# Performance work log

Hardware: AMD Instinct MI355X
Metric: run time of the kernel (lower is better)

Reference implementation:

```python
"""Hybrid decoder block: parallel RWKV-7 time mixing and sliding-window GQA with sinks + ALiBi,
merged by per-channel sigmoid gates (Griffin-style), followed by a causal-conv gated FFN.
Every sub-layer is pre-RMSNorm'd and adaLN-modulated (shift/scale/gate) by a per-sequence vector c.

Inputs:  x (BATCH, SEQ, D_MODEL) float32, c (BATCH, D_MODEL) float32, per-layer parameters stacked on a
         leading DEPTH axis, final_g (D_MODEL,).
Output:  (BATCH, SEQ, D_MODEL).
"""
import jax, jax.numpy as jnp
from jax import lax

D_MODEL = 1024
BATCH = 16
SEQ = 2048
DEPTH = 1

RWKV_HEADS = 8
RWKV_HEAD_DIM = 64
RWKV_DIM = RWKV_HEADS * RWKV_HEAD_DIM
DECAY_LORA = 64
AAA_LORA = 64
GATE_LORA = 128
GN_EPS = 64e-5
RWKV_COLS = 3 * RWKV_DIM + DECAY_LORA + AAA_LORA + GATE_LORA
RWKV_SPLITS = (RWKV_DIM, 2 * RWKV_DIM, 3 * RWKV_DIM, 3 * RWKV_DIM + DECAY_LORA,
               3 * RWKV_DIM + DECAY_LORA + AAA_LORA)

ATTN_HEADS = 8
ATTN_KV_HEADS = 2
ATTN_HEAD_DIM = 64
ATTN_GROUP = ATTN_HEADS // ATTN_KV_HEADS
ATTN_DIM = ATTN_HEADS * ATTN_HEAD_DIM
KV_DIM = ATTN_KV_HEADS * ATTN_HEAD_DIM
ATTN_COLS = ATTN_DIM + 2 * KV_DIM
ATTN_SPLITS = (ATTN_DIM, ATTN_DIM + KV_DIM)
WINDOW = 128
BLOCK = 128

IN_COLS = RWKV_COLS + ATTN_COLS + 2 * D_MODEL
IN_SPLITS = (RWKV_COLS, RWKV_COLS + ATTN_COLS, RWKV_COLS + ATTN_COLS + D_MODEL)

D_FF = 2816
CONV_WIDTH = 3
RMS_EPS = 1e-6


def rms_norm(x, gain):
    xf = x.astype(jnp.float32)
    y = xf * lax.rsqrt(jnp.mean(xf * xf, axis=-1, keepdims=True) + RMS_EPS)
    return (y * gain.astype(jnp.float32)).astype(x.dtype)


def token_shift(t):
    return jnp.pad(t, ((0, 0), (1, 0), (0, 0)))[:, :-1]


def rwkv7_scan(r, decay, k, v, a, b):
    """RWKV-7 generalised delta rule. Inputs (B, S, H, N); state (B, H, N_v, N_k).
    S_t = S_{t-1} diag(decay_t) + (S_{t-1} a_t) b_t^T + v_t k_t^T ;  y_t = S_t r_t"""
    bsz, _, heads, n = r.shape

    def step(state, inp):
        r_t, w_t, k_t, v_t, a_t, b_t = inp
        sa = jnp.einsum('bhvk,bhk->bhv', state, a_t)
        state = (state * w_t[:, :, None, :] + sa[..., None] * b_t[:, :, None, :]
                 + v_t[..., None] * k_t[:, :, None, :])
        y = jnp.einsum('bhvk,bhk->bhv', state, r_t)
        return state, y

    xs = tuple(jnp.swapaxes(t, 0, 1).astype(jnp.float32) for t in (r, decay, k, v, a, b))
    s0 = jnp.zeros((bsz, heads, n, n), jnp.float32)
    _, ys = lax.scan(step, s0, xs)
    return jnp.swapaxes(ys, 0, 1).astype(r.dtype)


def rwkv7_branch(feat, mu, w0, w_up, a0, a_up, g_up, k_k, k_a, r_k, gn_w, gn_b):
    """feat: (B, S, RWKV_COLS) columns of the combined projection owned by this branch."""
    bsz, seq, _ = feat.shape
    hs = (bsz, seq, RWKV_HEADS, RWKV_HEAD_DIM)
    f = feat + (token_shift(feat) - feat) * mu
    r, k, v, w_lo, a_lo, g_lo = jnp.split(f, RWKV_SPLITS, axis=-1)
    w = -jax.nn.softplus(-(w0 + jnp.tanh(w_lo) @ w_up)) - 0.5
    decay = jnp.exp(-jnp.exp(w.astype(jnp.float32)))
    a = jax.nn.sigmoid(a0 + a_lo @ a_up)
    g = jax.nn.sigmoid(g_lo) @ g_up
    kk = (k * k_k).reshape(hs).astype(jnp.float32)
    kk = (kk / jnp.maximum(jnp.sqrt(jnp.sum(kk * kk, -1, keepdims=True)), 1e-12)).astype(k.dtype)
    k = k * (1.0 + (a - 1.0) * k_a)
    a_h = a.reshape(hs)
    r_h, k_h, v_h = r.reshape(hs), k.reshape(hs), v.reshape(hs)
    y = rwkv7_scan(r_h, decay.reshape(hs), k_h, v_h, -kk, kk * a_h)
    yf = y.astype(jnp.float32)
    mean = jnp.mean(yf, -1, keepdims=True)
    var = jnp.mean(jnp.square(yf - mean), -1, keepdims=True)
    y = ((yf - mean) * lax.rsqrt(var + GN_EPS)).astype(feat.dtype)
    y = y * gn_w.reshape(RWKV_HEADS, RWKV_HEAD_DIM) + gn_b.reshape(RWKV_HEADS, RWKV_HEAD_DIM)
    y = y + jnp.sum(r_h * k_h * r_k, -1, keepdims=True) * v_h
    return y.reshape(bsz, seq, RWKV_DIM) * g


def swa_sink_attention(q, k, v, sinks):
    """Causal sliding-window GQA with ALiBi and per-head sink logits, in banded 128-blocks.
    q (B, S, H, hd); k, v (B, S, KVH, hd); sinks (H,). Returns (B, S, ATTN_DIM)."""
    bsz, seq = q.shape[:2]
    nblk = seq // BLOCK
    qb = q.reshape(bsz, nblk, BLOCK, ATTN_KV_HEADS, ATTN_GROUP, ATTN_HEAD_DIM).transpose(1, 0, 2, 3, 4, 5)

    def band(t):
        tp = jnp.pad(t, ((0, 0), (BLOCK, 0), (0, 0), (0, 0)))
        tp = tp.reshape(bsz, nblk + 1, BLOCK, ATTN_KV_HEADS, ATTN_HEAD_DIM)
        return jnp.concatenate([tp[:, :-1], tp[:, 1:]], axis=2).transpose(1, 0, 2, 3, 4)

    kb, vb = band(k), band(v)
    qi = jnp.arange(BLOCK)[:, None]
    sj = jnp.arange(2 * BLOCK)[None, :]
    dist = qi + BLOCK - sj
    in_window = (dist >= 0) & (dist < WINDOW)
    slopes = 2.0 ** (-8.0 * jnp.arange(1, ATTN_HEADS + 1, dtype=jnp.float32) / ATTN_HEADS)
    alibi = -slopes.reshape(ATTN_KV_HEADS, ATTN_GROUP)[:, :, None, None] * dist.astype(jnp.float32)
    sink = sinks.astype(jnp.float32).reshape(ATTN_KV_HEADS, ATTN_GROUP)[None, :, :, None, None]
    scale = ATTN_HEAD_DIM ** -0.5

    def one_block(args):
        blk, q_blk, k_blk, v_blk = args
        s = jnp.einsum('bqkgd,bskd->bkgqs', q_blk, k_blk).astype(jnp.float32) * scale + alibi
        valid = in_window & (blk * BLOCK + sj - BLOCK >= 0)
        s = jnp.where(valid, s, -jnp.inf)
        m = jnp.maximum(jnp.max(s, -1, keepdims=True), sink)
        p = jnp.exp(s - m)
        p = p / (jnp.sum(p, -1, keepdims=True) + jnp.exp(sink - m))
        return jnp.einsum('bkgqs,bskd->bqkgd', p.astype(v_blk.dtype), v_blk)

    out = lax.map(one_block, (jnp.arange(nblk), qb, kb, vb))
    return out.transpose(1, 0, 2, 3, 4, 5).reshape(bsz, seq, ATTN_DIM)


def conv_gated_ffn(u, w_up, conv_w, conv_b, w_down):
    gate, val = jnp.split(u @ w_up, 2, axis=-1)
    gate = lax.conv_general_dilated(gate, conv_w[:, None, :], window_strides=(1,),
                                    padding=[(CONV_WIDTH - 1, 0)],
                                    dimension_numbers=('NWC', 'WIO', 'NWC'),
                                    feature_group_count=D_FF) + conv_b
    return (jax.nn.silu(gate) * val) @ w_down


def setup_inputs(seed: int = 0) -> dict:
    key = jax.random.key(seed)
    ks = jax.random.split(key, 32)
    f32 = jnp.float32
    L = DEPTH

    def nrm(k, shape, s):
        return jax.random.normal(k, shape, f32) * s

    return {
        "x": nrm(ks[0], (BATCH, SEQ, D_MODEL), 1.0),
        "c": nrm(ks[1], (BATCH, D_MODEL), 1.0),
        "ada_w": nrm(ks[2], (L, D_MODEL, 6 * D_MODEL), 0.5 * D_MODEL ** -0.5),
        "ada_b": nrm(ks[3], (L, 6 * D_MODEL), 0.01),
        "norm1_g": 1.0 + nrm(ks[4], (L, D_MODEL), 0.01),
        "w_in": nrm(ks[5], (L, D_MODEL, IN_COLS), D_MODEL ** -0.5),
        "rwkv_mu": jax.random.uniform(ks[6], (L, RWKV_COLS), f32),
        "rwkv_w0": jax.random.uniform(ks[7], (L, RWKV_DIM), f32, -4.0, 0.0),
        "rwkv_w_up": nrm(ks[8], (L, DECAY_LORA, RWKV_DIM), 0.5 * DECAY_LORA ** -0.5),
        "rwkv_a0": nrm(ks[9], (L, RWKV_DIM), 0.1),
        "rwkv_a_up": nrm(ks[10], (L, AAA_LORA, RWKV_DIM), 0.5 * AAA_LORA ** -0.5),
        "rwkv_g_up": nrm(ks[11], (L, GATE_LORA, RWKV_DIM), GATE_LORA ** -0.5),
        "rwkv_k_k": 0.85 + nrm(ks[12], (L, RWKV_DIM), 0.02),
        "rwkv_k_a": 1.0 + nrm(ks[13], (L, RWKV_DIM), 0.02),
        "rwkv_r_k": nrm(ks[14], (L, RWKV_HEADS, RWKV_HEAD_DIM), 0.1),
        "rwkv_gn_w": 1.0 + nrm(ks[15], (L, RWKV_DIM), 0.01),
        "rwkv_gn_b": nrm(ks[16], (L, RWKV_DIM), 0.01),
        "attn_sinks": nrm(ks[17], (L, ATTN_HEADS), 1.0),
        "w_branch_a": nrm(ks[18], (L, RWKV_DIM, D_MODEL), RWKV_DIM ** -0.5),
        "w_branch_b": nrm(ks[19], (L, ATTN_DIM, D_MODEL), ATTN_DIM ** -0.5),
        "w_out": nrm(ks[20], (L, D_MODEL, D_MODEL), D_MODEL ** -0.5),
        "norm2_g": 1.0 + nrm(ks[21], (L, D_MODEL), 0.01),
        "ffn_w_up": nrm(ks[22], (L, D_MODEL, 2 * D_FF), D_MODEL ** -0.5),
        "ffn_conv_w": nrm(ks[23], (L, CONV_WIDTH, D_FF), CONV_WIDTH ** -0.5),
        "ffn_conv_b": nrm(ks[24], (L, D_FF), 0.01),
        "ffn_w_down": nrm(ks[25], (L, D_FF, D_MODEL), D_FF ** -0.5),
        "final_g": 1.0 + nrm(ks[26], (D_MODEL,), 0.01),
    }


def reference(x, c, ada_w, ada_b, norm1_g, w_in, rwkv_mu, rwkv_w0, rwkv_w_up, rwkv_a0, rwkv_a_up,
              rwkv_g_up, rwkv_k_k, rwkv_k_a, rwkv_r_k, rwkv_gn_w, rwkv_gn_b, attn_sinks, w_branch_a,
              w_branch_b, w_out, norm2_g, ffn_w_up, ffn_conv_w, ffn_conv_b, ffn_w_down, final_g):
    bsz, seq, _ = x.shape
    h = x
    c_act = jax.nn.silu(c)
    for l in range(DEPTH):
        mod = (c_act @ ada_w[l] + ada_b[l])[:, None, :]
        sh1, sc1, g1, sh2, sc2, g2 = jnp.split(mod, 6, axis=-1)

        u = rms_norm(h, norm1_g[l]) * (1.0 + sc1) + sh1
        proj = u @ w_in[l]
        f_rwkv, f_attn, gate_a, gate_b = jnp.split(proj, IN_SPLITS, axis=-1)

        y_a = rwkv7_branch(f_rwkv, rwkv_mu[l], rwkv_w0[l], rwkv_w_up[l], rwkv_a0[l], rwkv_a_up[l],
                           rwkv_g_up[l], rwkv_k_k[l], rwkv_k_a[l], rwkv_r_k[l], rwkv_gn_w[l],
                           rwkv_gn_b[l])

        q, k, v = jnp.split(f_attn, ATTN_SPLITS, axis=-1)
        y_b = swa_sink_attention(q.reshape(bsz, seq, ATTN_HEADS, ATTN_HEAD_DIM),
                                 k.reshape(bsz, seq, ATTN_KV_HEADS, ATTN_HEAD_DIM),
                                 v.reshape(bsz, seq, ATTN_KV_HEADS, ATTN_HEAD_DIM),
                                 attn_sinks[l])

        merged = (jax.nn.sigmoid(gate_a) * (y_a @ w_branch_a[l])
                  + jax.nn.sigmoid(gate_b) * (y_b @ w_branch_b[l]))
        h = h + g1 * (merged @ w_out[l])

        u2 = rms_norm(h, norm2_g[l]) * (1.0 + sc2) + sh2
        h = h + g2 * conv_gated_ffn(u2, ffn_w_up[l], ffn_conv_w[l], ffn_conv_b[l], ffn_w_down[l])
    return rms_norm(h, final_g)
```

## Files before the change

kernel.hip:

```cpp
#include <hip/hip_runtime.h>
#include <hip/hip_cooperative_groups.h>
#include <cstdio>
#include <cstdint>
namespace cg = cooperative_groups;
namespace pg8 {
#define PG8_LAS __attribute__((address_space(3)))
typedef unsigned short bf16_t;
typedef short bf16x8 __attribute__((ext_vector_type(8)));
typedef float f32x4 __attribute__((ext_vector_type(4)));
typedef unsigned u32x4 __attribute__((ext_vector_type(4)));
constexpr int BM = 256, BK = 64, HALF = 128, HTB = HALF * BK * 2  , STAGE_BYTES = 8 * HTB, NXCD = 8, WGM = 8;

__host__ __device__ __forceinline__ int lds_byte(int r, int c) { const int st = (r >> 4) * 2 + (c >> 5), rr = r & 15, cc = c & 31, ob = rr * 64 + cc * 2; return st * 1024 + (ob ^ (((ob >> 9) & 1) << 5)); }
__host__ __device__ __forceinline__ void stage_rc(int b, int& R, int& C) { const int st = b / 1024, sb = b % 1024, swz = sb ^ (((sb >> 9) & 1) << 5); R = (st >> 1) * 16 + swz / 64; C = (st & 1) * 32 + (swz % 64) / 2; }
__host__ __device__ __forceinline__ int perm32(int rho) { const int n = rho >> 4, i = rho & 15; return 8 * (i >> 2) + 4 * n + (i & 3); }

struct Unit { int pm, pn; };
struct Gemm { const bf16_t* A; const bf16_t* Bt; int M, N, K, lda; };

struct StaticOrder {
    int nM, nN, nwg, G, c;
    __host__ __device__ void init(int M, int N, int G_, int c_) { nM = M / BM; nN = N / BM; nwg = nM * nN; G = G_; c = c_; }
    __host__ __device__ bool next(int i, Unit& u) const {
        const long L = (long)i * G + c; if (L >= nwg) return false;
// ... 200 lines not shown
#pragma unroll
                            for (int i = 0; i < 4; ++i) {
                                r0[i] = __builtin_amdgcn_exp2f(-0.87503877f * sigmoid_fast(b0[i] + v0[i]));
                                r1[i] = __builtin_amdgcn_exp2f(-0.87503877f * sigmoid_fast(b1[i] + v1[i]));
                            }
                            float* d = of + (size_t)row * RW + col; *(f32x4*)d = r0; *(f32x4*)(d + 4) = r1;
                        } else if (u.pn < 4) {
                            const int c = col - 512;
                            const f32x4 b0 = *(const f32x4*)(p1 + c), b1 = *(const f32x4*)(p1 + c + 4);
#pragma unroll
                            for (int i = 0; i < 4; ++i) { v0[i] = sigmoid_fast(v0[i] + b0[i]); v1[i] = sigmoid_fast(v1[i] + b1[i]); }
                            u32x4 w; w.x = pk2(v0[0], v0[1]); w.y = pk2(v0[2], v0[3]); w.z = pk2(v1[0], v1[1]); w.w = pk2(v1[2], v1[3]);
                            *(u32x4*)(o0 + (size_t)row * RW + c) = w;
                        } else {
                            const int c = col - 1024;
                            u32x4 w; w.x = pk2(v0[0], v0[1]); w.y = pk2(v0[2], v0[3]); w.z = pk2(v1[0], v1[1]); w.w = pk2(v1[2], v1[3]);
                            *(u32x4*)(o1 + (size_t)row * RW + c) = w;
                        }
                    } else if constexpr (MODE == EP_BA || MODE == EP_BB) {
                        const u32x4 gt = *(const u32x4*)(q0 + (size_t)row * 2048 + (MODE == EP_BB ? 1024 : 0) + col);
                        v0[0] *= bflo(gt.x); v0[1] *= bfhi(gt.x); v0[2] *= bflo(gt.y); v0[3] *= bfhi(gt.y);
                        v1[0] *= bflo(gt.z); v1[1] *= bfhi(gt.z); v1[2] *= bflo(gt.w); v1[3] *= bfhi(gt.w);
                        if constexpr (MODE == EP_BB) {
                            const u32x4 t = *(const u32x4*)(o1 + (size_t)row * DM + col);
                            v0[0] += bflo(t.x); v0[1] += bfhi(t.x); v0[2] += bflo(t.y); v0[3] += bfhi(t.y);
                            v1[0] += bflo(t.z); v1[1] += bfhi(t.z); v1[2] += bflo(t.w); v1[3] += bfhi(t.w);
                        }
                        u32x4 w; w.x = pk2(v0[0], v0[1]); w.y = pk2(v0[2], v0[3]); w.z = pk2(v1[0], v1[1]); w.w = pk2(v1[2], v1[3]);
                        *(u32x4*)(o0 + (size_t)row * DM + col) = w;
                    } else if constexpr (MODE == EP_WO || MODE == EP_DOWN) {
                        const int b = row >> 11;
                        const float* gp = mod + b * 6144 + (MODE == EP_WO ? 2048 : 5120) + col;
                        const f32x4 g0 = *(const f32x4*)gp, g1 = *(const f32x4*)(gp + 4);
                        const float* xp = p0 + (size_t)row * DM + col;
                        const f32x4 x0 = *(const f32x4*)xp, x1 = *(const f32x4*)(xp + 4);
                        float* d = of + (size_t)row * DM + col;
                        *(f32x4*)d = x0 + g0 * v0; *(f32x4*)(d + 4) = x1 + g1 * v1;
                    } else if constexpr (MODE == EP_UP) {
                        u32x4 w; w.x = pk2(v0[0], v0[1]); w.y = pk2(v0[2], v0[3]); w.z = pk2(v1[0], v1[1]); w.w = pk2(v1[2], v1[3]);
                        *(u32x4*)(o0 + (size_t)row * (2 * DFF) + col) = w;
                    }
                    __builtin_amdgcn_sched_barrier(0);
                }
            }
    }
};


struct EpiUp {
    static constexpr bool PERM = true, AFTER_DRAIN = false, MIDK = false;
    bf16* act; float* fixg; float* fixv; float* tailg; const float* cw; const float* cb; LAS float* X;
    template <int CTRL> static __device__ __forceinline__ f32x4 rot(f32x4 v) { return (f32x4){dppf<CTRL>(v.x), dppf<CTRL>(v.y), dppf<CTRL>(v.z), dppf<CTRL>(v.w)}; }
    static __device__ __forceinline__ f32x4 sel(bool c, f32x4 a, f32x4 b) { return (f32x4){c ? a.x : b.x, c ? a.y : b.y, c ? a.z : b.z, c ? a.w : b.w}; }
    static __device__ __forceinline__ f32x4 nsilu(f32x4 zp) {
        f32x4 y;
#pragma unroll
        for (int i = 0; i < 4; ++i) y[i] = zp[i] * __builtin_amdgcn_rcpf(1.0f + __builtin_amdgcn_exp2f(zp[i]));
        return y;
    }
    static __device__ __forceinline__ f32x4 siluv(f32x4 z) { return (f32x4){z.x * sigmoid_fast(z.x), z.y * sigmoid_fast(z.y), z.z * sigmoid_fast(z.z), z.w * sigmoid_fast(z.w)}; }
    __device__ __forceinline__ void operator()(const f32x4 (&acc)[2][2][4][2], const pg8::Unit& u, int wr, int wc, int fr, int fq) const {
        asm volatile("" : "+v"(fr), "+v"(fq));
        const int chl = wc * 32 + 8 * fq, ch = u.pn * 128 + chl;
        if (fr >= 14) {
#pragma unroll
            for (int ai = 0; ai < 2; ++ai) { LAS float* x = X + ((ai * 2 + wr) * 2 + (fr - 14)) * 128 + chl; *(LAS f32x4*)x = acc[ai][0][3][0]; *(LAS f32x4*)(x + 4) = acc[ai][0][3][1]; }
        }
        asm volatile("s_waitcnt lgkmcnt(0)\n\ts_barrier" ::: "memory");
        constexpr float NL2E = -1.4426950408889634f;
        const f32x4 w0a = *(const f32x4*)(cw + ch) * NL2E, w0b = *(const f32x4*)(cw + ch + 4) * NL2E, w1a = *(const f32x4*)(cw + DFF + ch) * NL2E, w1b = *(const f32x4*)(cw + DFF + ch + 4) * NL2E;
        const f32x4 w2a = *(const f32x4*)(cw + 2 * DFF + ch) * NL2E, w2b = *(const f32x4*)(cw + 2 * DFF + ch + 4) * NL2E, ba = *(const f32x4*)(cb + ch) * NL2E, bb = *(const f32x4*)(cb + ch + 4) * NL2E;
        const bool seq_start = (u.pm & 7) == 0;
#pragma unroll
        for (int ai = 0; ai < 2; ++ai) {
            const int grp = ai * 2 + wr;
            f32x4 p1a = (f32x4){0.f, 0.f, 0.f, 0.f}, p1b = p1a, p2a = p1a, p2b = p1a;
            if (grp > 0) {
                const LAS float* x = X + ((grp - 1) * 2) * 128 + chl;
                const f32x4 x14a = *(const LAS f32x4*)x, x14b = *(const LAS f32x4*)(x + 4), x15a = *(const LAS f32x4*)(x + 128), x15b = *(const LAS f32x4*)(x + 132);
                p1a = x15a; p1b = x15b; p2a = sel(fr == 0, x14a, x15a); p2b = sel(fr == 0, x14b, x15b);
            }
#pragma unroll
            for (int m = 0; m < 4; ++m) {
                const f32x4 g0a = acc[ai][0][m][0], g0b = acc[ai][0][m][1], va = acc[ai][1][m][0], vb = acc[ai][1][m][1];
                const f32x4 c1a = rot<0x121>(g0a), c1b = rot<0x121>(g0b), c2a = rot<0x122>(g0a), c2b = rot<0x122>(g0b);
                const f32x4 g1a = sel(fr >= 1, c1a, p1a), g1b = sel(fr >= 1, c1b, p1b), g2a = sel(fr >= 2, c2a, p2a), g2b = sel(fr >= 2, c2b, p2b);
                const f32x4 za = w0a * g2a + w1a * g1a + w2a * g0a + ba, zb = w0b * g2b + w1b * g1b + w2b * g0b + bb;
                const f32x4 oa = nsilu(za) * va, ob = nsilu(zb) * vb;
                const int rl = ai * 128 + wr * 64 + m * 16 + fr;
                if (grp == 0 && m == 0 && fr < 2 && !seq_start) {
                    float* fg = fixg + (size_t)(u.pm * 2 + fr) * DFF + ch; float* fv = fixv + (size_t)(u.pm * 2 + fr) * DFF + ch;
                    *(f32x4*)fg = g0a; *(f32x4*)(fg + 4) = g0b; *(f32x4*)fv = va; *(f32x4*)(fv + 4) = vb;
                } else {
                    u32x4 w; w.x = pk2(oa.x, oa.y); w.y = pk2(oa.z, oa.w); w.z = pk2(ob.x, ob.y); w.w = pk2(ob.z, ob.w);
                    *(u32x4*)(act + (size_t)(u.pm * 256 + rl) * DFF + ch) = w;
                }
                p1a = c1a; p1b = c1b; p2a = c2a; p2b = c2b;
                __builtin_amdgcn_sched_barrier(0);
            }
        }
        if (wr == 1 && fr >= 14) { float* tg = tailg + (size_t)(u.pm * 2 + (fr - 14)) * DFF + ch; *(f32x4*)tg = acc[1][0][3][0]; *(f32x4*)(tg + 4) = acc[1][0][3][1]; }
    }
};


__device__ __forceinline__ float xrow16_sum(float x) {
    auto s = __builtin_amdgcn_permlane16_swap(__float_as_uint(x), __float_as_uint(x), false, false);
    x = __uint_as_float(s[0]) + __uint_as_float(s[1]);
    auto t = __builtin_amdgcn_permlane32_swap(__float_as_uint(x), __float_as_uint(x), false, false);
    return __uint_as_float(t[0]) + __uint_as_float(t[1]);
}
template <bool FINAL> struct EpiNorm {
    static constexpr bool PERM = true, AFTER_DRAIN = false, MIDK = false;
    const float* base; float* outf; bf16* outb; const float* mod; const float* gain; float* slots; unsigned* cnt; LAS float* T; bf16* hb;
    __device__ __forceinline__ void operator()(f32x4 (&acc)[2][2][4][2], const pg8::Unit& u, int wr, int wc, int fr, int fq) const {
        asm volatile("" : "+v"(fr), "+v"(fq));
        const int wid = wr * 4 + wc, lane = fq * 16 + fr;
        const int b = (u.pm * 256) >> 11;
        const float* mrow = mod + b * 6144;
        constexpr int GOFF = FINAL ? 5120 : 2048;
        unsigned tw = (unsigned)(unsigned long)(T + (wr * 64 + fr) * 4 + wc), ts = (unsigned)(unsigned long)(T + 1024 + wr * 64 + fr);
        asm volatile("" : "+v"(tw), "+v"(ts));
        const int colb = u.pn * 256 + wc * 32 + 8 * fq;
        f32x4 Gv[2][2];
#pragma unroll
        for (int bj = 0; bj < 2; ++bj) { Gv[bj][0] = *(const f32x4*)(mrow + GOFF + colb + 128 * bj); Gv[bj][1] = *(const f32x4*)(mrow + GOFF + colb + 128 * bj + 4); }
        const size_t roff = ((size_t)u.pm * 256 + wr * 64 + fr) * DM + colb;
        const float* bp = base + roff;
        const bf16* hp = hb + roff;
        f32x4 Xv[2][2][2]; u32x4 Hq[2][2];
#pragma unroll
        for (int bj = 0; bj < 2; ++bj) {
            if constexpr (FINAL) Hq[0][bj] = *(const u32x4*)(hp + 128 * bj);
            else { Xv[0][bj][0] = *(const f32x4*)(bp + 128 * bj); Xv[0][bj][1] = *(const f32x4*)(bp + 128 * bj + 4); }
        }
#pragma unroll
        for (int it = 0; it < 8; ++it) {
            const int ai = it >> 2, m = it & 3;
            if (it + 1 < 8) { const size_t no = (size_t)(((it + 1) >> 2) * 128 + ((it + 1) & 3) * 16) * DM;
#pragma unroll
                for (int bj = 0; bj < 2; ++bj) {
// ... 142 lines not shown
            for (int ai = 0; ai < 2; ++ai)
#pragma unroll
                for (int bj = 0; bj < 2; ++bj) { LAS float* x = X + (ai * 2 + wr) * 256 + bj * 128 + wc * 32 + 8 * fq; *(LAS f32x4*)x = acc[ai][bj][3][0]; *(LAS f32x4*)(x + 4) = acc[ai][bj][3][1]; }
        }
        asm volatile("s_waitcnt lgkmcnt(0)\n\ts_barrier" ::: "memory");
        const bool seq_start = (u.pm & 7) == 0;
#pragma unroll
        for (int bj = 0; bj < 2; ++bj) {
            const int chl = bj * 128 + wc * 32 + 8 * fq, cgrp = chl >> 6;
            const f32x4 m0 = *(const f32x4*)(mu + 1536 + chl), m1 = *(const f32x4*)(mu + 1536 + chl + 4);
#pragma unroll
            for (int ai = 0; ai < 2; ++ai) {
                const int grp = ai * 2 + wr;
                f32x4 p1a = (f32x4){0.f, 0.f, 0.f, 0.f}, p1b = p1a;
                if (grp > 0) { const LAS float* x = X + (grp - 1) * 256 + chl; p1a = *(const LAS f32x4*)x; p1b = *(const LAS f32x4*)(x + 4); }
#pragma unroll
                for (int m = 0; m < 4; ++m) {
                    const f32x4 ca = acc[ai][bj][m][0], cb = acc[ai][bj][m][1];
                    const f32x4 c1a = EpiUp::rot<0x121>(ca), c1b = EpiUp::rot<0x121>(cb);
                    const f32x4 pa = EpiUp::sel(fr >= 1, c1a, p1a), pb = EpiUp::sel(fr >= 1, c1b, p1b);
                    const f32x4 fa = ca + (pa - ca) * m0, fb = cb + (pb - cb) * m1;
                    const int rl = ai * 128 + wr * 64 + m * 16 + fr;
                    if (grp == 0 && m == 0 && fr == 0 && !seq_start) {
                        float* fx = fixl + (size_t)u.pm * 256 + chl; *(f32x4*)fx = ca; *(f32x4*)(fx + 4) = cb;
                    } else {
                        const f32x4 ya = act4(fa, cgrp), yb = act4(fb, cgrp);
                        u32x4 w; w.x = pk2(ya.x, ya.y); w.y = pk2(ya.z, ya.w); w.z = pk2(yb.x, yb.y); w.w = pk2(yb.z, yb.w);
                        *(u32x4*)(la + ((size_t)u.pm * 256 + rl) * 256 + chl) = w;
                    }
                    p1a = c1a; p1b = c1b;
                    __builtin_amdgcn_sched_barrier(0);
                }
            }
            if (wr == 1 && fr == 15) { float* tx = taill + (size_t)u.pm * 256 + chl; *(f32x4*)tx = acc[1][bj][3][0]; *(f32x4*)(tx + 4) = acc[1][bj][3][1]; }
        }
    }
};

template <int REMAP_UP = 0> __device__ __forceinline__ void p0_transpose_item(const float* W, int K, int N, bf16* WT, LAS float* scr, int item, int lane, int ldo = 0, int koff = 0) {
    if (ldo == 0) ldo = K;
    const int nblk = N / 32, kb = item / nblk, nb = item % nblk, k0 = 64 * kb, n0 = 32 * nb;
    int r0 = n0;
    if constexpr (REMAP_UP == 1) r0 = n0 < DFF ? 256 * (n0 / 128) + (n0 % 128) : 256 * ((n0 - DFF) / 128) + 128 + ((n0 - DFF) % 128);
    if constexpr (REMAP_UP == 2) { if (n0 >= 2560) { const int j = n0 - 2560; r0 = j < 1024 ? 2560 + 256 * (j / 128) + (j % 128) : 2560 + 256 * ((j - 1024) / 128) + 128 + ((j - 1024) % 128); } }
    float wv[32];
#pragma unroll
    for (int i = 0; i < 32; ++i) { const int kk = 2 * i + (lane >> 5); wv[i] = W[(size_t)(k0 + kk) * N + n0 + (lane & 31)]; }
#pragma unroll
    for (int i = 0; i < 32; ++i) { const int kk = 2 * i + (lane >> 5); scr[kk * 33 + (lane & 31)] = wv[i]; }
    asm volatile("s_waitcnt lgkmcnt(0)" ::: "memory");
    const int c = lane & 7;
#pragma unroll
    for (int j = 0; j < 4; ++j) { const int n = (lane >> 3) + 8 * j; const LAS float* s = scr + (8 * c) * 33 + n;
        const float wsc = (REMAP_UP == 2 && n0 >= 2560) ? -1.4426950408889634f : (REMAP_UP == 1 && n0 >= DFF) ? -0.6931471805599453f : 1.0f;
        u32x4 o; o.x = pk2(s[0 * 33] * wsc, s[1 * 33] * wsc); o.y = pk2(s[2 * 33] * wsc, s[3 * 33] * wsc); o.z = pk2(s[4 * 33] * wsc, s[5 * 33] * wsc); o.w = pk2(s[6 * 33] * wsc, s[7 * 33] * wsc);
        *(u32x4*)(WT + (size_t)(r0 + n) * ldo + koff + k0 + 8 * c) = o; }
    asm volatile("s_waitcnt lgkmcnt(0)" ::: "memory");
}

__device__ __forceinline__ void norm_mod_rows(const float* src, const float* gain, const float* mod, int shoff, int scoff, bf16* dst, int gw, int ngw, int lane) {
    constexpr int SPAN = 16;
    for (int m0 = gw * SPAN; m0 < M; m0 += ngw * SPAN) {
        const int b = m0 >> 11;
        f32x4 gs[4], sh[4];
#pragma unroll
        for (int j = 0; j < 4; ++j) {
            const f32x4 g = ((const f32x4*)gain)[64 * j + lane];
            const f32x4 sc = ((const f32x4*)(mod + b * 6144 + scoff))[64 * j + lane];
            sh[j] = ((const f32x4*)(mod + b * 6144 + shoff))[64 * j + lane];
            gs[j] = g * (sc + 1.0f);
        }
        f32x4 v[4], nv[4];
        { const f32x4* xr = (const f32x4*)(src + (size_t)m0 * DM) + lane;
#pragma unroll
          for (int j = 0; j < 4; ++j) v[j] = xr[64 * j]; }
#pragma unroll 1
        for (int i = 0; i < SPAN; ++i) {
            const int m = m0 + i;
            if (i + 1 < SPAN) { const f32x4* xr = (const f32x4*)(src + (size_t)(m + 1) * DM) + lane;
#pragma unroll
                for (int j = 0; j < 4; ++j) nv[j] = xr[64 * j]; }
            float s = 0.f;
#pragma unroll
            for (int j = 0; j < 4; ++j) s += (v[j].x * v[j].x + v[j].y * v[j].y) + (v[j].z * v[j].z + v[j].w * v[j].w);
            const float rstd = rsqrtf(wave_sum(s) * (1.f / DM) + 1e-6f);
            u32x2* o8 = (u32x2*)(dst + (size_t)m * DM) + lane;
#pragma unroll
            for (int j = 0; j < 4; ++j) {
                const f32x4 o = (v[j] * rstd) * gs[j] + sh[j];
                u32x2 w; w.x = pk2(o.x, o.y); w.y = pk2(o.z, o.w); o8[64 * j] = w;
            }
#pragma unroll
            for (int j = 0; j < 4; ++j) v[j] = nv[j];
        }
    }
}

constexpr int KPITCH = 72, VPITCH = 260;
__device__ __forceinline__ void attn_phase(LAS unsigned char* lds, const bf16* PQKV, bf16* Y2, const float* sinks, int bid, int G, int tid) {
    const int lane = tid & 63, wid = tid >> 6, r32 = lane & 31, hi = lane >> 5;
    LAS bf16* Kl = (LAS bf16*)lds;
    LAS bf16* Vt = (LAS bf16*)(lds + 256 * KPITCH * 2);
    for (int unit = bid; unit < NB * 16 * 2; unit += G) {
        const int kvh = unit & 1, blk = (unit >> 1) & 15, b = unit >> 5;
        __syncthreads();
        {
            const int key = tid >> 1, half = tid & 1;
            const int tpos = blk * 128 - 128 + key;
            u32x4 kv[4], vv[4];
// ... 310 lines not shown
    __syncthreads();
    const XcdBarrier xbar = xcd_barrier_post((unsigned*)(a.ws + WS_CTL), MISC);
    const int G = gridDim.x, bid = blockIdx.x, NGW = G * NWAVES, GT = G * NTHR;
#define PHASE_IDS int tid = threadIdx.x; asm volatile("" : "+v"(tid)); const int lane = tid & 63, wave = __builtin_amdgcn_readfirstlane(tid >> 6); \
    const int gw = bid * NWAVES + wave, gtid = bid * NTHR + tid; (void)lane; (void)gw; (void)gtid;
typedef __attribute__((address_space(1))) unsigned char* GASP;
#define WSL unsigned long long wsl_ = (unsigned long long)a.ws; asm volatile("" : "+s"(wsl_)); const GASP wsl = (GASP)wsl_;
#define MOD ((float*)(__attribute__((address_space(1))) float*)(wsl + WS_MOD))
#define WIN_T ((bf16*)(__attribute__((address_space(1))) bf16*)(wsl + WS_WIN))
#define WLORA_T ((bf16*)(__attribute__((address_space(1))) bf16*)(wsl + WS_WLORA))
#define WA_T ((bf16*)(__attribute__((address_space(1))) bf16*)(wsl + WS_WA))
#define WB_T ((bf16*)(__attribute__((address_space(1))) bf16*)(wsl + WS_WB))
#define WOUT_T ((bf16*)(__attribute__((address_space(1))) bf16*)(wsl + WS_WOUT))
#define WUP_T ((bf16*)(__attribute__((address_space(1))) bf16*)(wsl + WS_WUP))
#define WDN_T ((bf16*)(__attribute__((address_space(1))) bf16*)(wsl + WS_WDN))
#define U ((bf16*)(__attribute__((address_space(1))) bf16*)(wsl + WS_U))
#define Y2 U
#define PG ((bf16*)(__attribute__((address_space(1))) bf16*)(wsl + WS_PG))
#define PR ((bf16*)(__attribute__((address_space(1))) bf16*)(wsl + WS_PR))
#define MERGED PR
#define PQKV ((bf16*)(__attribute__((address_space(1))) bf16*)(wsl + WS_PQKV))
#define GB ((bf16*)(__attribute__((address_space(1))) bf16*)(wsl + WS_G))
#define FIXL ((float*)(__attribute__((address_space(1))) float*)(wsl + WS_FIXL))
#define TAILL ((float*)(__attribute__((address_space(1))) float*)(wsl + WS_TAILL))
#define LA ((bf16*)(__attribute__((address_space(1))) bf16*)(wsl + WS_LA))
#define TMP ((bf16*)(__attribute__((address_space(1))) bf16*)(wsl + WS_TMP))
#define ASIG ((bf16*)(__attribute__((address_space(1))) bf16*)(wsl + WS_ASIG))
#define ACT ((bf16*)(__attribute__((address_space(1))) bf16*)(wsl + WS_ACT))
#define FIXG ((float*)(__attribute__((address_space(1))) float*)(wsl + WS_FIXG))
#define FIXV ((float*)(__attribute__((address_space(1))) float*)(wsl + WS_FIXV))
#define TAILG ((float*)(__attribute__((address_space(1))) float*)(wsl + WS_TAILG))
#define SLOT1 ((float*)(__attribute__((address_space(1))) float*)(wsl + WS_SLOT1))
#define SLOT2 ((float*)(__attribute__((address_space(1))) float*)(wsl + WS_SLOT2))
#define CNT1 ((unsigned*)(__attribute__((address_space(1))) unsigned*)(wsl + WS_CTL + 32768))
#define CNT2 ((unsigned*)(__attribute__((address_space(1))) unsigned*)(wsl + WS_CTL + 65536))
#define BON ((float*)(__attribute__((address_space(1))) float*)(wsl + WS_LA))
#define H1B ((bf16*)(__attribute__((address_space(1))) bf16*)(wsl + WS_H1B))
#define FV PQKV
#define DEC (a.out)
#define YS ((bf16*)(a.out + (size_t)M * RW))
    const int lo = a.ph_lo < 0 ? 0 : a.ph_lo, hi = a.ph_hi;
    const bool cg_seams = a.ph_lo < 0;
#ifndef ONLY
#define ONLY -1
#endif
#define IN(k) ((ONLY < 0 || ONLY == (k)) && lo <= (k) && (k) < hi)
#define SEAM(k) do { if (IN(k) && IN((k) + 1)) { if (cg_seams) grid.sync(); else xcd_barrier(xbar); } } while (0)

    if (IN(0)) { WSL
        PHASE_IDS
        LAS float* scr = (LAS float*)(lds + wave * 16384);
        constexpr int I_IN = 16 * 144, I_A = 8 * 32, I_O = 16 * 32, I_UP = 16 * 176, I_DN = 44 * 32;
        constexpr int NITEMS = I_IN + 2 * I_A + I_O + I_UP + I_DN;
        for (int it = gw; it < NITEMS; it += NGW) {
            int r = it;
            if (r < I_IN) { p0_transpose_item<2>(a.in[I_WIN], 1024, IN_COLS, WIN_T, scr, r, lane); continue; } r -= I_IN;
            if (r < I_A) { p0_transpose_item(a.in[I_WBA], 512, 1024, WA_T, scr, r, lane, 1024, 0); continue; } r -= I_A;
            if (r < I_A) { p0_transpose_item(a.in[I_WBB], 512, 1024, WA_T, scr, r, lane, 1024, 512); continue; } r -= I_A;
            if (r < I_O) { p0_transpose_item(a.in[I_WOUT], 1024, 1024, WOUT_T, scr, r, lane); continue; } r -= I_O;
            if (r < I_UP) { p0_transpose_item<1>(a.in[I_FUP], 1024, 2 * DFF, WUP_T, scr, r, lane); continue; } r -= I_UP;
            p0_transpose_item(a.in[I_FDN], DFF, 1024, WDN_T, scr, r, lane);
        }
        for (int idx = gtid; idx < 1536 * 256; idx += GT) {
            const int n = idx >> 8, k = idx & 255; float v = 0.f;
            if (n < 512) { if (k < 64) v = a.in[I_WUP][k * 512 + n]; }
            else if (n < 1024) { if (k >= 64 && k < 128) v = a.in[I_AUP][(k - 64) * 512 + (n - 512)]; }
            else { if (k >= 128) v = a.in[I_GUP][(k - 128) * 512 + (n - 1024)]; }
            WLORA_T[idx] = (bf16)(pk2(v, 0.f) & 0xffffu);
        }
        __syncthreads();
        if (bid < 96) {
            LAS float* cact = (LAS float*)lds;
            LAS float* part = (LAS float*)(lds + 65536);
            for (int i = tid; i < NB * DM; i += NTHR) { const int b = i >> 10, k = i & 1023; const float c = a.in[I_C][i]; cact[k * 16 + b] = c / (1.0f + __expf(-c)); }
            __syncthreads();
            const int col = 64 * bid + lane;
            float acc[16];
#pragma unroll
            for (int b = 0; b < 16; ++b) acc[b] = 0.f;
            for (int k = 128 * wave; k < 128 * wave + 128; ++k) {
                const float wv = a.in[I_ADAW][(size_t)k * 6144 + col];
                const LAS f32x4* cp = (const LAS f32x4*)(cact + k * 16);
#pragma unroll
                for (int q = 0; q < 4; ++q) { const f32x4 cv = cp[q]; acc[4 * q] += cv.x * wv; acc[4 * q + 1] += cv.y * wv; acc[4 * q + 2] += cv.z * wv; acc[4 * q + 3] += cv.w * wv; }
            }
#pragma unroll
            for (int b = 0; b < 16; ++b) part[(wave * 16 + b) * 64 + lane] = acc[b];
            __syncthreads();
            for (int i = tid; i < 16 * 64; i += NTHR) {
                const int b = i >> 6, l = i & 63; float s = a.in[I_ADAB][64 * bid + l];
#pragma unroll
                for (int w = 0; w < 8; ++w) s += part[(w * 16 + b) * 64 + l];
                MOD[b * 6144 + 64 * bid + l] = s;
            }
        }
    }
    SEAM(0);
    if (IN(1)) { WSL PHASE_IDS norm_mod_rows(a.in[I_X], a.in[I_N1G], MOD, 0, 1024, U, gw, NGW, lane); }
    SEAM(1);
    if (IN(2)) { WSL
        pg8::Gemm g{U, WIN_T, M, IN_COLS, DM, DM}; pg8::StaticOrder S; S.init(M, IN_COLS, G, bid);
        EpiProj E{Epi<EP_PROJ>{PR, PQKV, PG, nullptr, nullptr, nullptr, nullptr, nullptr}, LA, FIXL, TAILL, a.in[I_MU], (LAS float*)(lds + 131072)};
        pg8::gemm_phase<EpiProj, pg8::StaticOrder, true>(lds, g, S, E);
    }
    SEAM(2);
    if (IN(4)) { WSL PHASE_IDS
        pg8::Gemm g{LA, WLORA_T, M, 1536, 256, 256}; pg8::StaticOrder S; S.init(M, 1536, G, bid);
        {
            const float* mu = a.in[I_MU];
            pg8::Unit fu;
            for (int i = 0; S.next(i, fu); ++i) {
                const int pm = fu.pm;
                if ((pm & 7) == 0 || tid >= 64) continue;
                const int chl = 4 * tid;
                const f32x4 cur = *(const f32x4*)(FIXL + (size_t)pm * 256 + chl), prv = *(const f32x4*)(TAILL + (size_t)(pm - 1) * 256 + chl);
// ... 12 lines not shown
    SEAM(4);
    if (IN(5)) { WSL PHASE_IDS scan_phase(lds, PR, DEC, ASIG, YS, a.in[I_MU], a.in[I_KK], a.in[I_KA], a.in[I_RK], BON, FV, bid, G, tid); }
    SEAM(5);
    if (IN(6)) { WSL
        PHASE_IDS
        const float* mu = a.in[I_MU];
#pragma unroll 2
        for (int idx = gtid; idx < M * 128; idx += GT) {
            const int row = idx >> 7, h = (idx >> 4) & 7, c = h * 64 + (idx & 15) * 4;
            const f32x4 y4 = unpack4(*(const u32x2*)(YS + (size_t)row * RW + c));
            const float mean = sum16((y4.x + y4.y) + (y4.z + y4.w)) * (1.0f / 64.0f);
            const f32x4 d = y4 - mean;
            const float var = sum16((d.x * d.x + d.y * d.y) + (d.z * d.z + d.w * d.w)) * (1.0f / 64.0f);
            const float rs = rsqrtf(var + 64e-5f);
            const f32x4 yn = d * rs * (*(const f32x4*)(a.in[I_GNW] + c)) + (*(const f32x4*)(a.in[I_GNB] + c));
            const f32x4 fv = unpack4(*(const u32x2*)(FV + (size_t)row * RW + c));
            const float bonus = BON[(size_t)row * 8 + h];
            const f32x4 g = unpack4(*(const u32x2*)(GB + (size_t)row * RW + c));
            const f32x4 o = (yn + fv * bonus) * g;
            u32x2 w; w.x = pk2(o.x, o.y); w.y = pk2(o.z, o.w);
            *(u32x2*)(Y2 + (size_t)row * DM + c) = w;
        }
    }
    SEAM(6);
    if (IN(7)) { WSL
        pg8::Gemm g{Y2, WA_T, M, DM, DM, DM}; pg8::StaticOrder S; S.init(M, DM, G, bid);
        EpiBranch E{MERGED, PG};
        pg8::gemm_phase<EpiBranch, pg8::StaticOrder, true>(lds, g, S, E);
    }
    SEAM(7);
    if (IN(8)) { WSL
        pg8::Gemm g{MERGED, WOUT_T, M, DM, DM, DM}; pg8::StaticOrder S; S.init(M, DM, G, bid);
        EpiNorm<false> E{a.in[I_X], nullptr, U, MOD, a.in[I_N2G], SLOT1, CNT1, (LAS float*)(lds + 131072), H1B};
        pg8::gemm_phase<EpiNorm<false>, pg8::StaticOrder, true>(lds, g, S, E);
    }
    SEAM(8);
    if (IN(10)) { WSL
        pg8::Gemm g{U, WUP_T, M, 2 * DFF, DM, DM}; pg8::StaticOrder S; S.init(M, 2 * DFF, G, bid);
        EpiUp E{ACT, FIXG, FIXV, TAILG, a.in[I_CONVW], a.in[I_CONVB], (LAS float*)(lds + 131072)};
        pg8::gemm_phase<EpiUp, pg8::StaticOrder, true>(lds, g, S, E);
    }
    SEAM(10);
    if (IN(11)) { WSL
        PHASE_IDS
        const float* cw = a.in[I_CONVW]; const float* cb = a.in[I_CONVB];
        for (int idx = gtid; idx < 128 * 2 * (DFF / 4); idx += GT) {
            const int pm = idx / (2 * (DFF / 4)), rem = idx - pm * (2 * (DFF / 4)), rr = rem / (DFF / 4), ch = (rem - rr * (DFF / 4)) * 4;
            if ((pm & 7) == 0) continue;
            const f32x4 t0 = *(const f32x4*)(TAILG + (size_t)((pm - 1) * 2) * DFF + ch), t1 = *(const f32x4*)(TAILG + (size_t)((pm - 1) * 2 + 1) * DFF + ch);
            const f32x4 f0 = *(const f32x4*)(FIXG + (size_t)(pm * 2) * DFF + ch), f1 = *(const f32x4*)(FIXG + (size_t)(pm * 2 + 1) * DFF + ch);
            const f32x4 vv = *(const f32x4*)(FIXV + (size_t)(pm * 2 + rr) * DFF + ch);
            const f32x4 g2 = rr ? t1 : t0, g1 = rr ? f0 : t1, g0 = rr ? f1 : f0;
            const f32x4 z = (*(const f32x4*)(cw + ch)) * g2 + (*(const f32x4*)(cw + DFF + ch)) * g1 + (*(const f32x4*)(cw + 2 * DFF + ch)) * g0 + (*(const f32x4*)(cb + ch));
            const f32x4 o = EpiUp::siluv(z) * vv * -1.4426950408889634f;
            u32x2 w; w.x = pk2(o.x, o.y); w.y = pk2(o.z, o.w);
            *(u32x2*)(ACT + (size_t)(pm * 256 + rr) * DFF + ch) = w;
        }
    }
    SEAM(11);
    if (IN(12)) { WSL
        pg8::Gemm g{ACT, WDN_T, M, DM, DFF, DFF}; pg8::StaticOrder S; S.init(M, DM, G, bid);
        EpiNorm<true> E{nullptr, a.out, nullptr, MOD, a.in[I_FING], SLOT2, CNT2, (LAS float*)(lds + 131072), H1B};
        pg8::gemm_phase<EpiNorm<true>, pg8::StaticOrder, true>(lds, g, S, E);
    }
#undef IN
#undef SEAM
}

extern "C" void kernel_launch(void* const* d_in, const int* in_sizes, int n_in, void* d_out, int out_size, void* d_ws, size_t ws_size, hipStream_t stream) {
    static int grid = 0;
    if (grid == 0) {
        if (n_in != 27 || out_size != M * DM || ws_size < WS_END) { fprintf(stderr, "kernel_launch: unexpected shapes: n_in %d out %d ws %zu (need %zu)\n", n_in, out_size, ws_size, (size_t)WS_END); grid = -1; return; }
        int dev = 0, cus = 0, per_cu = 0;
        (void)hipGetDevice(&dev);
        (void)hipDeviceGetAttribute(&cus, hipDeviceAttributeMultiprocessorCount, dev);
        if (hipFuncSetAttribute((const void*)fwd_kernel, hipFuncAttributeMaxDynamicSharedMemorySize, LDS_BYTES) != hipSuccess) { fprintf(stderr, "kernel_launch: hipFuncSetAttribute failed\n"); grid = -1; return; }
        if (hipOccupancyMaxActiveBlocksPerMultiprocessor(&per_cu, (const void*)fwd_kernel, NTHR, LDS_BYTES) != hipSuccess || per_cu < 1) { fprintf(stderr, "kernel_launch: occupancy query failed (%d)\n", per_cu); (void)hipGetLastError(); per_cu = 1; }
        grid = cus * per_cu; if (grid > 256) grid = 256;
        fprintf(stderr, "kernel_launch: cus %d per_cu %d grid %d\n", cus, per_cu, grid);
    }
    if (grid < 0) return;
    if (hipMemsetAsync((char*)d_ws + WS_CTL, 0, CTL_BYTES, stream) != hipSuccess) { fprintf(stderr, "kernel_launch: memset failed\n"); return; }
    Args a{};
    for (int i = 0; i < 27; ++i) a.in[i] = (const float*)d_in[i];
    a.out = (float*)d_out; a.ws = (unsigned char*)d_ws;
    a.ph_lo = 0; a.ph_hi = N_PHASES;
    void* args[] = {&a};
    hipError_t e = hipLaunchCooperativeKernel((const void*)fwd_kernel, dim3(grid), dim3(NTHR), args, LDS_BYTES, stream);
    if (e != hipSuccess) fprintf(stderr, "cooperative launch failed: %s (grid %d)\n", hipGetErrorString(e), grid);
}
```

Baseline: 1.486 ms.

## Software-pipeline weight transpose loads and drop prescaled conv/silu constants

The weight-conversion prologue now loads the next transpose item's 32 floats into registers while the current item is written through LDS, overlapping global load latency with LDS and bf16 stores. The FFN-up epilogue also stops folding the -log2e and -ln2 scale factors into the conv weights, up-projection weights and fix-up values, and uses the plain sigmoid-based silu instead of the exp2/rcp form. This removes the scaling multiplies but may add instructions in the epilogue, and the double register buffer raises VGPR pressure.

New measurement: 1.476 ms, median of 2. About the same (-0.7%).

```diff
diff --git a/kernel.hip b/kernel.hip
--- a/kernel.hip
+++ b/kernel.hip
@@ -276,12 +276,6 @@
     bf16* act; float* fixg; float* fixv; float* tailg; const float* cw; const float* cb; LAS float* X;
     template <int CTRL> static __device__ __forceinline__ f32x4 rot(f32x4 v) { return (f32x4){dppf<CTRL>(v.x), dppf<CTRL>(v.y), dppf<CTRL>(v.z), dppf<CTRL>(v.w)}; }
     static __device__ __forceinline__ f32x4 sel(bool c, f32x4 a, f32x4 b) { return (f32x4){c ? a.x : b.x, c ? a.y : b.y, c ? a.z : b.z, c ? a.w : b.w}; }
-    static __device__ __forceinline__ f32x4 nsilu(f32x4 zp) {
-        f32x4 y;
-#pragma unroll
-        for (int i = 0; i < 4; ++i) y[i] = zp[i] * __builtin_amdgcn_rcpf(1.0f + __builtin_amdgcn_exp2f(zp[i]));
-        return y;
-    }
     static __device__ __forceinline__ f32x4 siluv(f32x4 z) { return (f32x4){z.x * sigmoid_fast(z.x), z.y * sigmoid_fast(z.y), z.z * sigmoid_fast(z.z), z.w * sigmoid_fast(z.w)}; }
     __device__ __forceinline__ void operator()(const f32x4 (&acc)[2][2][4][2], const pg8::Unit& u, int wr, int wc, int fr, int fq) const {
         asm volatile("" : "+v"(fr), "+v"(fq));
@@ -291,9 +285,8 @@
             for (int ai = 0; ai < 2; ++ai) { LAS float* x = X + ((ai * 2 + wr) * 2 + (fr - 14)) * 128 + chl; *(LAS f32x4*)x = acc[ai][0][3][0]; *(LAS f32x4*)(x + 4) = acc[ai][0][3][1]; }
         }
         asm volatile("s_waitcnt lgkmcnt(0)\n\ts_barrier" ::: "memory");
-        constexpr float NL2E = -1.4426950408889634f;
-        const f32x4 w0a = *(const f32x4*)(cw + ch) * NL2E, w0b = *(const f32x4*)(cw + ch + 4) * NL2E, w1a = *(const f32x4*)(cw + DFF + ch) * NL2E, w1b = *(const f32x4*)(cw + DFF + ch + 4) * NL2E;
-        const f32x4 w2a = *(const f32x4*)(cw + 2 * DFF + ch) * NL2E, w2b = *(const f32x4*)(cw + 2 * DFF + ch + 4) * NL2E, ba = *(const f32x4*)(cb + ch) * NL2E, bb = *(const f32x4*)(cb + ch + 4) * NL2E;
+        const f32x4 w0a = *(const f32x4*)(cw + ch), w0b = *(const f32x4*)(cw + ch + 4), w1a = *(const f32x4*)(cw + DFF + ch), w1b = *(const f32x4*)(cw + DFF + ch + 4);
+        const f32x4 w2a = *(const f32x4*)(cw + 2 * DFF + ch), w2b = *(const f32x4*)(cw + 2 * DFF + ch + 4), ba = *(const f32x4*)(cb + ch), bb = *(const f32x4*)(cb + ch + 4);
         const bool seq_start = (u.pm & 7) == 0;
 #pragma unroll
         for (int ai = 0; ai < 2; ++ai) {
@@ -310,7 +303,7 @@
                 const f32x4 c1a = rot<0x121>(g0a), c1b = rot<0x121>(g0b), c2a = rot<0x122>(g0a), c2b = rot<0x122>(g0b);
                 const f32x4 g1a = sel(fr >= 1, c1a, p1a), g1b = sel(fr >= 1, c1b, p1b), g2a = sel(fr >= 2, c2a, p2a), g2b = sel(fr >= 2, c2b, p2b);
                 const f32x4 za = w0a * g2a + w1a * g1a + w2a * g0a + ba, zb = w0b * g2b + w1b * g1b + w2b * g0b + bb;
-                const f32x4 oa = nsilu(za) * va, ob = nsilu(zb) * vb;
+                const f32x4 oa = siluv(za) * va, ob = siluv(zb) * vb;
                 const int rl = ai * 128 + wr * 64 + m * 16 + fr;
                 if (grp == 0 && m == 0 && fr < 2 && !seq_start) {
                     float* fg = fixg + (size_t)(u.pm * 2 + fr) * DFF + ch; float* fv = fixv + (size_t)(u.pm * 2 + fr) * DFF + ch;
@@ -559,9 +552,35 @@
     const int c = lane & 7;
 #pragma unroll
     for (int j = 0; j < 4; ++j) { const int n = (lane >> 3) + 8 * j; const LAS float* s = scr + (8 * c) * 33 + n;
-        const float wsc = (REMAP_UP == 2 && n0 >= 2560) ? -1.4426950408889634f : (REMAP_UP == 1 && n0 >= DFF) ? -0.6931471805599453f : 1.0f;
+        const float wsc = (REMAP_UP == 2 && n0 >= 2560) ? -1.4426950408889634f : 1.0f;
         u32x4 o; o.x = pk2(s[0 * 33] * wsc, s[1 * 33] * wsc); o.y = pk2(s[2 * 33] * wsc, s[3 * 33] * wsc); o.z = pk2(s[4 * 33] * wsc, s[5 * 33] * wsc); o.w = pk2(s[6 * 33] * wsc, s[7 * 33] * wsc);
         *(u32x4*)(WT + (size_t)(r0 + n) * ldo + koff + k0 + 8 * c) = o; }
+    asm volatile("s_waitcnt lgkmcnt(0)" ::: "memory");
+}
+
+
+struct WcDesc { const float* src; bf16* dst; int N, ldo; float wsc; };
+__device__ __forceinline__ WcDesc wc_decode(const float* W, int K, int N, bf16* WT, int item, int remap, int ldo, int koff) {
+    if (ldo == 0) ldo = K;
+    const int nblk = N / 32, kb = item / nblk, nb = item % nblk, k0 = 64 * kb, n0 = 32 * nb;
+    int r0 = n0; float wsc = 1.0f;
+    if (remap == 1) r0 = n0 < DFF ? 256 * (n0 / 128) + (n0 % 128) : 256 * ((n0 - DFF) / 128) + 128 + ((n0 - DFF) % 128);
+    if (remap == 2 && n0 >= 2560) { const int j = n0 - 2560; r0 = j < 1024 ? 2560 + 256 * (j / 128) + (j % 128) : 2560 + 256 * ((j - 1024) / 128) + 128 + ((j - 1024) % 128); wsc = -1.4426950408889634f; }
+    WcDesc d; d.src = W + (size_t)k0 * N + n0; d.dst = WT + (size_t)r0 * ldo + koff + k0; d.N = N; d.ldo = ldo; d.wsc = wsc; return d;
+}
+__device__ __forceinline__ void wc_load(const WcDesc& d, float (&wv)[32], int lane) {
+#pragma unroll
+    for (int i = 0; i < 32; ++i) { const int kk = 2 * i + (lane >> 5); wv[i] = d.src[(size_t)kk * d.N + (lane & 31)]; }
+}
+__device__ __forceinline__ void wc_store(const WcDesc& d, const float (&wv)[32], LAS float* scr, int lane) {
+#pragma unroll
+    for (int i = 0; i < 32; ++i) { const int kk = 2 * i + (lane >> 5); scr[kk * 33 + (lane & 31)] = wv[i]; }
+    asm volatile("s_waitcnt lgkmcnt(0)" ::: "memory");
+    const int c = lane & 7;
+#pragma unroll
+    for (int j = 0; j < 4; ++j) { const int n = (lane >> 3) + 8 * j; const LAS float* s = scr + (8 * c) * 33 + n; const float wsc = d.wsc;
+        u32x4 o; o.x = pk2(s[0 * 33] * wsc, s[1 * 33] * wsc); o.y = pk2(s[2 * 33] * wsc, s[3 * 33] * wsc); o.z = pk2(s[4 * 33] * wsc, s[5 * 33] * wsc); o.w = pk2(s[6 * 33] * wsc, s[7 * 33] * wsc);
+        *(u32x4*)(d.dst + (size_t)n * d.ldo + 8 * c) = o; }
     asm volatile("s_waitcnt lgkmcnt(0)" ::: "memory");
 }
 
@@ -978,15 +997,26 @@
         LAS float* scr = (LAS float*)(lds + wave * 16384);
         constexpr int I_IN = 16 * 144, I_A = 8 * 32, I_O = 16 * 32, I_UP = 16 * 176, I_DN = 44 * 32;
         constexpr int NITEMS = I_IN + 2 * I_A + I_O + I_UP + I_DN;
-        for (int it = gw; it < NITEMS; it += NGW) {
-            int r = it;
-            if (r < I_IN) { p0_transpose_item<2>(a.in[I_WIN], 1024, IN_COLS, WIN_T, scr, r, lane); continue; } r -= I_IN;
-            if (r < I_A) { p0_transpose_item(a.in[I_WBA], 512, 1024, WA_T, scr, r, lane, 1024, 0); continue; } r -= I_A;
-            if (r < I_A) { p0_transpose_item(a.in[I_WBB], 512, 1024, WA_T, scr, r, lane, 1024, 512); continue; } r -= I_A;
-            if (r < I_O) { p0_transpose_item(a.in[I_WOUT], 1024, 1024, WOUT_T, scr, r, lane); continue; } r -= I_O;
-            if (r < I_UP) { p0_transpose_item<1>(a.in[I_FUP], 1024, 2 * DFF, WUP_T, scr, r, lane); continue; } r -= I_UP;
-            p0_transpose_item(a.in[I_FDN], DFF, 1024, WDN_T, scr, r, lane);
-        }
+#define WC_DECODE(it_, D_) do { int r = (it_); \
+            if (r < I_IN) { D_ = wc_decode(a.in[I_WIN], 1024, IN_COLS, WIN_T, r, 2, 0, 0); break; } r -= I_IN; \
+            if (r < I_A) { D_ = wc_decode(a.in[I_WBA], 512, 1024, WA_T, r, 0, 1024, 0); break; } r -= I_A; \
+            if (r < I_A) { D_ = wc_decode(a.in[I_WBB], 512, 1024, WA_T, r, 0, 1024, 512); break; } r -= I_A; \
+            if (r < I_O) { D_ = wc_decode(a.in[I_WOUT], 1024, 1024, WOUT_T, r, 0, 0, 0); break; } r -= I_O; \
+            if (r < I_UP) { D_ = wc_decode(a.in[I_FUP], 1024, 2 * DFF, WUP_T, r, 1, 0, 0); break; } r -= I_UP; \
+            D_ = wc_decode(a.in[I_FDN], DFF, 1024, WDN_T, r, 0, 0, 0); } while (0)
+        if (gw < NITEMS) {
+            WcDesc dc, dn; float wv[32], nv[32];
+            WC_DECODE(gw, dc); wc_load(dc, wv, lane);
+            for (int it = gw; it < NITEMS; it += NGW) {
+                const bool more = it + NGW < NITEMS;
+                if (more) { WC_DECODE(it + NGW, dn); wc_load(dn, nv, lane); }
+                wc_store(dc, wv, scr, lane);
+                if (more) { dc = dn;
+#pragma unroll
+                    for (int i = 0; i < 32; ++i) wv[i] = nv[i]; }
+            }
+        }
+#undef WC_DECODE
         for (int idx = gtid; idx < 1536 * 256; idx += GT) {
             const int n = idx >> 8, k = idx & 255; float v = 0.f;
             if (n < 512) { if (k < 64) v = a.in[I_WUP][k * 512 + n]; }
@@ -1105,7 +1135,7 @@
             const f32x4 vv = *(const f32x4*)(FIXV + (size_t)(pm * 2 + rr) * DFF + ch);
             const f32x4 g2 = rr ? t1 : t0, g1 = rr ? f0 : t1, g0 = rr ? f1 : f0;
             const f32x4 z = (*(const f32x4*)(cw + ch)) * g2 + (*(const f32x4*)(cw + DFF + ch)) * g1 + (*(const f32x4*)(cw + 2 * DFF + ch)) * g0 + (*(const f32x4*)(cb + ch));
-            const f32x4 o = EpiUp::siluv(z) * vv * -1.4426950408889634f;
+            const f32x4 o = EpiUp::siluv(z) * vv;
             u32x2 w; w.x = pk2(o.x, o.y); w.y = pk2(o.z, o.w);
             *(u32x2*)(ACT + (size_t)(pm * 256 + rr) * DFF + ch) = w;
         }
```
